# Kernel tuning notes

Hardware: AMD Instinct MI355X
Metric: run time of the kernel (lower is better)

Reference implementation:

```python
import math
import jax, jax.numpy as jnp
from jax import lax

D_MODEL = 1024
BATCH = 32
SEQ = 2048
DEPTH = 2
DEC_BATCH = 16
DEC_SEQ = 64
PAST_LEN = 2048

CHUNK = 64
N_META = 16
RMS_EPS = 1e-6
SSD_HEADS = 16
SSD_HEAD_DIM = 64
SSD_GROUPS = 2
SSD_HPG = SSD_HEADS // SSD_GROUPS
SSD_STATE = 64
SSD_WIDTH = SSD_HEADS * SSD_HEAD_DIM
CONV_W = 4
CONV_DIM = SSD_WIDTH + 2 * SSD_GROUPS * SSD_STATE
S5_WIDTH = D_MODEL // 2
S5_GROUP_CH = 16
S5_GROUPS = S5_WIDTH // S5_GROUP_CH
S5_STATE = 64
SB_HEADS = 8
SB_HEAD_DIM = 64
SB_WIDTH = SB_HEADS * SB_HEAD_DIM
SB_BLOCK = 128
SB_SCALE = 1.0 / math.sqrt(SB_HEAD_DIM)
N_BRANCH = 3
D_FF = 4 * D_MODEL
OFF_Z = 0
OFF_XBC = OFF_Z + SSD_WIDTH
OFF_DT = OFF_XBC + CONV_DIM
OFF_U = OFF_DT + SSD_HEADS
OFF_Q = OFF_U + S5_WIDTH
OFF_K = OFF_Q + SB_WIDTH
OFF_V = OFF_K + SB_WIDTH
OFF_GATE = OFF_V + SB_WIDTH
IN_COLS = OFF_GATE + N_BRANCH * D_MODEL


def rmsnorm(x, g):
    xf = x.astype(jnp.float32)
    return (xf * lax.rsqrt(jnp.mean(xf * xf, axis=-1, keepdims=True) + RMS_EPS)).astype(x.dtype) * g


def causal_dwconv(x, hist, w, b):
    xp = jnp.concatenate([hist.astype(x.dtype), x], axis=1)
    T = x.shape[1]
    y = b
    for k in range(CONV_W):
        y = y + xp[:, k:k + T] * w[k]
    return y, xp[:, -(CONV_W - 1):]


def ssd_scan(x, dt, a, bm, cm, s0):
    bsz, T = x.shape[:2]
    nc = T // CHUNK
    blk = lambda t: t.reshape((bsz, nc, CHUNK) + t.shape[2:])
    x, dt, bm, cm = blk(x), blk(dt), blk(bm), blk(cm)
    a_cum = jnp.cumsum(dt * a, axis=2)
    seg = a_cum[:, :, :, None] - a_cum[:, :, None]
    causal = jnp.tril(jnp.ones((CHUNK, CHUNK), bool))[:, :, None, None]
    decay = jnp.exp(jnp.where(causal, seg, -jnp.inf))
    cb = jnp.einsum('bcign,bcjgn->bcijg', cm, bm)
    y_diag = jnp.einsum('bcijgh,bcjghp->bcighp', cb[..., None] * decay * dt[:, :, None], x)
    to_end = jnp.exp(a_cum[:, :, -1:] - a_cum) * dt
    blk_states = jnp.einsum('bcjgn,bcjgh,bcjghp->bcghpn', bm, to_end, x)
    blk_decay = jnp.exp(a_cum[:, :, -1])

    def step(s, inp):
        dec, st = inp
        return dec[..., None, None] * s + st, s

    s_final, s_in = lax.scan(step, s0.astype(jnp.float32),
                             (jnp.moveaxis(blk_decay, 1, 0), jnp.moveaxis(blk_states, 1, 0)))
    s_in = jnp.moveaxis(s_in, 0, 1)
    y_off = jnp.einsum('bcign,bcghpn,bcigh->bcighp', cm, s_in, jnp.exp(a_cum))
    return (y_diag + y_off).reshape((bsz, T) + x.shape[3:]), s_final


def ssd_branch(h, w_z, w_xbc, w_dt, conv_hist, s0, conv_w, conv_b, dt_bias, a_log, d_skip, norm_w, front):
    bsz, T, _ = h.shape
    z = h @ w_z
    xbc, conv_new = causal_dwconv(h @ w_xbc, conv_hist, conv_w, conv_b)
    xbc = jax.nn.silu(xbc)
    n_bc = SSD_GROUPS * SSD_STATE
    xs = xbc[..., :SSD_WIDTH].reshape(bsz, T, SSD_GROUPS, SSD_HPG, SSD_HEAD_DIM)
    bm = xbc[..., SSD_WIDTH:SSD_WIDTH + n_bc].reshape(bsz, T, SSD_GROUPS, SSD_STATE)
    cm = xbc[..., SSD_WIDTH + n_bc:].reshape(bsz, T, SSD_GROUPS, SSD_STATE)
    dt = jax.nn.softplus((h @ w_dt + dt_bias).astype(jnp.float32)).reshape(bsz, T, SSD_GROUPS, SSD_HPG)
    a = -jnp.exp(a_log.astype(jnp.float32)).reshape(SSD_GROUPS, SSD_HPG)
    back = (-(front + T)) % CHUNK
    pad = lambda t: jnp.pad(t, [(0, 0), (front, back)] + [(0, 0)] * (t.ndim - 2))
    y, s_new = ssd_scan(pad(xs), pad(dt), a, pad(bm), pad(cm), s0)
    y = y[:, front:front + T] + d_skip.reshape(SSD_GROUPS, SSD_HPG)[:, :, None] * xs
    y = y.reshape(bsz, T, SSD_WIDTH) * jax.nn.silu(z)
    gw = SSD_WIDTH // SSD_GROUPS
    y = rmsnorm(y.reshape(bsz, T, SSD_GROUPS, gw), norm_w.reshape(SSD_GROUPS, gw)).reshape(bsz, T, SSD_WIDTH)
    return y.astype(h.dtype), conv_new, s_new


def _complex_affine_combine(e1, e2):
    ar1, ai1, br1, bi1 = e1
    ar2, ai2, br2, bi2 = e2
    return (ar1 * ar2 - ai1 * ai2, ar1 * ai2 + ai1 * ar2,
            ar2 * br1 - ai2 * bi1 + br2, ar2 * bi1 + ai2 * br1 + bi2)


def s5_branch(u, s_re0, s_im0, lam_re, lam_im, log_step, b_re, b_im, c_re, c_im, d_skip):
    f32 = jnp.float32
    bsz, T, _ = u.shape
    ug = u.reshape(bsz, T, S5_GROUPS, S5_GROUP_CH).astype(f32)
    lr, li = lam_re.astype(f32), lam_im.astype(f32)
    step = jnp.exp(log_step.astype(f32))[:, None]
    mag = jnp.exp(lr * step)
    ab_re, ab_im = mag * jnp.cos(li * step), mag * jnp.sin(li * step)
    den = lr * lr + li * li
    nr = ab_re - 1.0
    f_re = (nr * lr + ab_im * li) / den
    f_im = (ab_im * lr - nr * li) / den
    br, bi = b_re.astype(f32), b_im.astype(f32)
    bb_re = f_re[..., None] * br - f_im[..., None] * bi
    bb_im = f_re[..., None] * bi + f_im[..., None] * br
    bu_re = jnp.einsum('btgh,gph->btgp', ug, bb_re)
    bu_im = jnp.einsum('btgh,gph->btgp', ug, bb_im)
    sr, si = s_re0.astype(f32), s_im0.astype(f32)
    bu_re = bu_re.at[:, 0].add(ab_re * sr - ab_im * si)
    bu_im = bu_im.at[:, 0].add(ab_re * si + ab_im * sr)
    a_re = jnp.broadcast_to(ab_re, (1, T) + ab_re.shape)
    a_im = jnp.broadcast_to(ab_im, (1, T) + ab_im.shape)
    _, _, x_re, x_im = lax.associative_scan(_complex_affine_combine, (a_re, a_im, bu_re, bu_im), axis=1)
    y = (jnp.einsum('btgp,ghp->btgh', x_re, c_re.astype(f32))
         - jnp.einsum('btgp,ghp->btgh', x_im, c_im.astype(f32)) + d_skip * ug)
    return y.reshape(bsz, T, S5_WIDTH).astype(u.dtype), x_re[:, -1], x_im[:, -1]


def stick_breaking(q, k, v):
    tq, tk = q.shape[1], k.shape[1]
    n_hist = tk - tq
    outs = []
    for start in range(0, tq, SB_BLOCK):
        end = min(start + SB_BLOCK, tq)
        kend = n_hist + end
        z = jnp.einsum('bqhd,bkhd->bhqk', q[:, start:end], k[:, :kend]).astype(jnp.float32) * SB_SCALE
        q_pos = n_hist + jnp.arange(start, end)
        k_pos = jnp.arange(kend)
        mask = k_pos[None, :] < q_pos[:, None]
        log_keep = jnp.where(mask, jax.nn.log_sigmoid(-z), 0.0)
        later = lax.cumsum(log_keep, axis=3, reverse=True) - log_keep
        w = jnp.where(mask, jnp.exp(jax.nn.log_sigmoid(z) + later), 0.0)
        outs.append(jnp.einsum('bhqk,bkhd->bqhd', w.astype(v.dtype), v[:, :kend]))
    return jnp.concatenate(outs, axis=1)


def trunk_layer(x, k_hist, v_hist, conv_hist, ssd_s0, s5_re0, s5_im0, front, lp):
    bsz, T, _ = x.shape
    w_in = lp['w_in']
    col = lambda off, n: w_in[:, off:off + n]
    h = rmsnorm(x, lp['norm_mix'])
    y_a, conv_new, ssd_new = ssd_branch(h, col(OFF_Z, SSD_WIDTH), col(OFF_XBC, CONV_DIM), col(OFF_DT, SSD_HEADS),
                                        conv_hist, ssd_s0, lp['conv_w'], lp['conv_b'], lp['dt_bias'],
                                        lp['a_log'], lp['d_ssd'], lp['norm_ssd'], front)
    y_b, s5_re, s5_im = s5_branch(h @ col(OFF_U, S5_WIDTH), s5_re0, s5_im0, lp['lam_re'], lp['lam_im'],
                                  lp['log_step'], lp['b_re'], lp['b_im'], lp['c_re'], lp['c_im'], lp['d_s5'])
    glu = jax.nn.gelu(y_b) @ lp['w_glu']
    out_b = glu[..., :D_MODEL] * jax.nn.sigmoid(glu[..., D_MODEL:])
    heads = lambda t: t.reshape(bsz, T, SB_HEADS, SB_HEAD_DIM)
    q = rmsnorm(heads(h @ col(OFF_Q, SB_WIDTH)), lp['q_norm'])
    k = rmsnorm(heads(h @ col(OFF_K, SB_WIDTH)), lp['k_norm'])
    v = heads(h @ col(OFF_V, SB_WIDTH))
    o_c = stick_breaking(q, jnp.concatenate([k_hist.astype(k.dtype), k], axis=1),
                         jnp.concatenate([v_hist.astype(v.dtype), v], axis=1))
    gates = jax.nn.sigmoid(h @ col(OFF_GATE, N_BRANCH * D_MODEL)).reshape(bsz, T, N_BRANCH, D_MODEL)
    mix = (gates[:, :, 0] * (y_a @ lp['w_lift_a']) + gates[:, :, 1] * out_b
           + gates[:, :, 2] * (o_c.reshape(bsz, T, SB_WIDTH) @ lp['w_lift_c']))
    x = x + mix @ lp['w_out']
    h2 = rmsnorm(x, lp['norm_ffn'])
    x = x + jnp.square(jax.nn.relu(h2 @ lp['w_up'])) @ lp['w_down']
    return x, k, v, conv_new, ssd_new, s5_re, s5_im


def setup_inputs(seed: int = 0) -> dict:
    key = jax.random.key(seed)
    ks = jax.random.split(key, 40)
    f32 = jnp.float32
    L = DEPTH

    def nrm(i, shape, scale):
        return jax.random.normal(ks[i], shape, f32) * scale

    def unif(i, shape, lo, hi):
        return jax.random.uniform(ks[i], shape, f32, lo, hi)

    dt0 = jnp.exp(unif(13, (L, SSD_HEADS), math.log(1e-3), math.log(1e-1)))
    n = jnp.arange(S5_STATE, dtype=f32)
    return {
        'x_prompt': nrm(0, (BATCH, SEQ, D_MODEL), 1.0),
        'x_sample': nrm(1, (DEC_BATCH, DEC_SEQ, D_MODEL), 1.0),
        'cache_k': nrm(2, (L, DEC_BATCH, PAST_LEN, SB_HEADS, SB_HEAD_DIM), 1.0),
        'cache_v': nrm(3, (L, DEC_BATCH, PAST_LEN, SB_HEADS, SB_HEAD_DIM), 1.0),
        'state_conv': nrm(4, (L, DEC_BATCH, CONV_W - 1, CONV_DIM), 1.0),
        'state_ssd': nrm(5, (L, DEC_BATCH, SSD_GROUPS, SSD_HPG, SSD_HEAD_DIM, SSD_STATE), 0.1),
        'state_s5_re': nrm(6, (L, DEC_BATCH, S5_GROUPS, S5_STATE), 0.1),
        'state_s5_im': nrm(7, (L, DEC_BATCH, S5_GROUPS, S5_STATE), 0.1),
        'meta_tokens': nrm(8, (N_META, D_MODEL), 1.0),
        'norm_mix': 1.0 + nrm(9, (L, D_MODEL), 0.02),
        'w_in': nrm(10, (L, D_MODEL, IN_COLS), D_MODEL ** -0.5),
        'conv_w': nrm(11, (L, CONV_W, CONV_DIM), CONV_W ** -0.5),
        'conv_b': nrm(12, (L, CONV_DIM), 0.01),
        'dt_bias': dt0 + jnp.log(-jnp.expm1(-dt0)),
        'a_log': jnp.log(unif(14, (L, SSD_HEADS), 1.0, 16.0)),
        'd_ssd': 1.0 + nrm(15, (L, SSD_HEADS), 0.02),
        'norm_ssd': 1.0 + nrm(16, (L, SSD_WIDTH), 0.02),
# ... rest of the reference not shown
```

## Files before the change

kernel.hip:

```cpp
#include <hip/hip_runtime.h>
#include <hip/hip_cooperative_groups.h>
#include <cstdio>
#include <cstdint>
namespace cg = cooperative_groups;

#ifndef MULTI_LAUNCH
#define MULTI_LAUNCH 0
#endif

typedef unsigned short bf16_t;
typedef short bf16x8 __attribute__((ext_vector_type(8)));
typedef float f32x4 __attribute__((ext_vector_type(4)));
typedef unsigned u32x4 __attribute__((ext_vector_type(4)));
typedef unsigned u32x2 __attribute__((ext_vector_type(2)));
#define LAS __attribute__((address_space(3)))

constexpr int D = 1024, NROWS = 67072, NS0 = 65536, NM0 = 66560;
constexpr int TP = 2064, TS = 64, NB_P = 32, NB_S = 16, PAST = 2048;
constexpr int IN_COLS = 7440, N1 = 7680;
constexpr int SSQ_SLOTS = NM0 + 32 * 32;
constexpr float EPS = 1e-6f;
constexpr size_t O_YP = 0, O_YS = 67108864ull, O_KP = O_YS + 1048576ull, SZ_KP = 2ull * 32 * 2064 * 512, O_VP = O_KP + SZ_KP,
                 O_CONVP = O_VP + SZ_KP, O_SSDP = O_CONVP + 2ull * 32 * 3 * 1280, O_S5RP = O_SSDP + 2ull * 32 * 16 * 4096, O_S5IP = O_S5RP + 2ull * 32 * 2048,
                 O_KS = O_S5IP + 2ull * 32 * 2048, O_VS = O_KS + 2ull * 16 * 64 * 512, O_CONVS = O_VS + 2ull * 16 * 64 * 512, O_SSDS = O_CONVS + 2ull * 16 * 3 * 1280,
// ... 206 lines not shown
                        rs = rsqrtf(ss * (1.f / 64.f) + EPS); }
                    if (seg == 0) { bf16_t* rp = Q + (size_t)row * 512 + head * 64 + 4 * fq;
#pragma unroll
                        for (int bj = 0; bj < 2; ++bj)
#pragma unroll
                            for (int n = 0; n < 2; ++n) { const f32x4 v = acc[ai][bj][m][n] * rs * wv[bj][n]; u32x2 o; o[0] = pk2(v[0], v[1]); o[1] = pk2(v[2], v[3]); *(u32x2*)(rp + 32 * bj + 16 * n) = o; }
                    } else { float* rp = out + k_off(layer, row) + (seg == 2 ? (row >= NS0 && row < NM0 ? (O_VS - O_KS) : (O_VP - O_KP)) : 0) + head * 64 + 4 * fq;
#pragma unroll
                        for (int bj = 0; bj < 2; ++bj)
#pragma unroll
                            for (int n = 0; n < 2; ++n) { const f32x4 v = acc[ai][bj][m][n] * rs * wv[bj][n]; *(f32x4*)(rp + 32 * bj + 16 * n) = v; } } }
        } else {
            if (wc == 0) {
#pragma unroll
                for (int ai = 0; ai < 2; ++ai)
#pragma unroll
                    for (int m = 0; m < 4; ++m) *(f32x4*)(DT + (size_t)(rowb + ai * 128 + m * 16) * 16 + 4 * fq) = acc[ai][0][m][0];
            }
        }
    }
};
struct EpiGlu {
    bf16_t* OB;
    __device__ __forceinline__ void operator()(const f32x4 (&acc)[2][2][4][2], const Unit& u, int wr, int wc, int fr, int fq) const {
        const int rowb = u.pm * 256 + wr * 64 + fr, colb = u.pn * 128 + wc * 32 + fq * 4;
#pragma unroll
        for (int ai = 0; ai < 2; ++ai)
#pragma unroll
            for (int m = 0; m < 4; ++m) { bf16_t* rp = OB + (size_t)(rowb + ai * 128 + m * 16) * 1024 + colb;
#pragma unroll
                for (int n = 0; n < 2; ++n) { const f32x4 a = acc[ai][0][m][n], g = acc[ai][1][m][n];
                    u32x2 o; o[0] = pk2(a[0] * sigmoidf_(g[0]), a[1] * sigmoidf_(g[1])); o[1] = pk2(a[2] * sigmoidf_(g[2]), a[3] * sigmoidf_(g[3])); *(u32x2*)(rp + n * 16) = o; } }
    }
};
struct EpiMix {
    bf16_t* R; const bf16_t* G; const bf16_t* OB; int accum;
    __device__ __forceinline__ void operator()(const f32x4 (&acc)[2][2][4][2], const Unit& u, int wr, int wc, int fr, int fq) const {
        const int rowb = u.pm * 256 + wr * 64 + fr, colb = u.pn * 256 + wc * 32 + fq * 4;
#pragma unroll
        for (int ai = 0; ai < 2; ++ai)
#pragma unroll
            for (int m = 0; m < 4; ++m) { const int row = rowb + ai * 128 + m * 16;
#pragma unroll
                for (int bj = 0; bj < 2; ++bj)
#pragma unroll
                    for (int n = 0; n < 2; ++n) { const int col = colb + bj * 128 + n * 16; f32x4 v = acc[ai][bj][m][n];
                        const u32x2 gw = *(const u32x2*)(G + (size_t)row * 3072 + col);
                        v = v * (f32x4){lo_f(gw[0]), hi_f(gw[0]), lo_f(gw[1]), hi_f(gw[1])};
                        if (OB) { const u32x2 g1 = *(const u32x2*)(G + (size_t)row * 3072 + 1024 + col), ob = *(const u32x2*)(OB + (size_t)row * 1024 + col);
                            v = v + (f32x4){lo_f(g1[0]), hi_f(g1[0]), lo_f(g1[1]), hi_f(g1[1])} * (f32x4){lo_f(ob[0]), hi_f(ob[0]), lo_f(ob[1]), hi_f(ob[1])}; }
                        bf16_t* rp = R + (size_t)row * 1024 + col;
                        if (accum) { const u32x2 rw = ld_l2_u32x2(rp); v = v + (f32x4){lo_f(rw[0]), hi_f(rw[0]), lo_f(rw[1]), hi_f(rw[1])}; }
                        u32x2 o; o[0] = pk2(v[0], v[1]); o[1] = pk2(v[2], v[3]); *(u32x2*)rp = o; } }
    }
};
struct EpiRes {
    float* out; float* xmeta;
    __device__ __forceinline__ void operator()(const f32x4 (&acc)[2][2][4][2], const Unit& u, int wr, int wc, int fr, int fq) const {
        const int rowb = u.pm * 256 + wr * 64 + fr, colb = u.pn * 256 + wc * 32 + fq * 4;
        float* base = (u.pm * 256 < NM0) ? out : xmeta - (size_t)NM0 * 1024;
#pragma unroll
        for (int ai = 0; ai < 2; ++ai)
#pragma unroll
            for (int m = 0; m < 4; ++m) { float* rp = base + (size_t)(rowb + ai * 128 + m * 16) * 1024 + colb;
#pragma unroll
                for (int bj = 0; bj < 2; ++bj)
#pragma unroll
                    for (int n = 0; n < 2; ++n) { f32x4* q = (f32x4*)(rp + bj * 128 + n * 16); *q = *q + acc[ai][bj][m][n]; } }
    }
};
struct EpiUp {
    bf16_t* ACT;
    __device__ __forceinline__ void operator()(const f32x4 (&acc)[2][2][4][2], const Unit& u, int wr, int wc, int fr, int fq) const {
        const int rowb = u.pm * 256 + wr * 64 + fr, colb = u.pn * 256 + wc * 32 + fq * 4;
#pragma unroll
        for (int ai = 0; ai < 2; ++ai)
#pragma unroll
            for (int m = 0; m < 4; ++m) { bf16_t* rp = ACT + (size_t)(rowb + ai * 128 + m * 16) * 4096 + colb;
#pragma unroll
                for (int bj = 0; bj < 2; ++bj)
#pragma unroll
                    for (int n = 0; n < 2; ++n) { f32x4 v = acc[ai][bj][m][n];
#pragma unroll
                        for (int j = 0; j < 4; ++j) { const float r = fmaxf(v[j], 0.f); v[j] = r * r; }
                        u32x2 o; o[0] = pk2(v[0], v[1]); o[1] = pk2(v[2], v[3]); *(u32x2*)(rp + bj * 128 + n * 16) = o; } }
    }
};

__device__ __forceinline__ int col_in(int n) {
    if (n < 2304) return n;
    if (n < 2816) return n + 16;
    if (n < 4352) { const int w0 = n - 2816, seg = w0 >> 9, w = w0 & 511, tile = w >> 8, ct = w & 255, bj = ct >> 7, wc = (ct >> 5) & 3, ww = ct & 31;
        return 2832 + seg * 512 + (tile * 4 + wc) * 64 + 32 * bj + ww; }
    if (n < 7424) return n + 16;
    if (n < 7440) return 2304 + (n - 7424);
    return -1;
}
template <int MAP>
__device__ __forceinline__ void prep_w(bf16_t* dst, const float* src, int K, int N, int ld, const float* scale, size_t gtid, size_t gsz) {
    const size_t items = (size_t)(K / 8) * N;
    for (size_t it = gtid; it < items; it += gsz) {
        const int n = (int)(it % N), k8 = (int)(it / N);
        const int c = MAP == 1 ? col_in(n) : (MAP == 2 ? (((n >> 7) & 1) * 1024 + (n >> 8) * 128 + (n & 127)) : n);
        float v[8];
#pragma unroll
        for (int kk = 0; kk < 8; ++kk) { const int k = k8 * 8 + kk; float x = (c >= 0) ? src[(size_t)k * ld + c] : 0.f; if (scale) x *= scale[k]; v[kk] = x; }
        u32x4 o; o[0] = pk2(v[0], v[1]); o[1] = pk2(v[2], v[3]); o[2] = pk2(v[4], v[5]); o[3] = pk2(v[6], v[7]);
        *(u32x4*)(dst + (size_t)n * K + k8 * 8) = o;
    }
}
__device__ __forceinline__ void rmsnorm_rows(CPar p, const float* g, int from_inputs) {
    const int lane = ltid() & 63, gw = lbid() * 8 + (ltid() >> 6), ngw = lgdim() * 8;
    bf16_t* HB = (bf16_t*)(p->ws + WS_HB);
    f32x4 gv[4];
#pragma unroll
    for (int j = 0; j < 4; ++j) gv[j] = *(const f32x4*)(g + lane * 4 + 256 * j);
    for (int r = gw; r < NROWS; r += ngw) {
        float* xl = xloc(p, r);
        const float* src = xl;
        if (from_inputs) src = r < NS0 ? p->in[I_XP] + (size_t)r * 1024 : (r < NM0 ? p->in[I_XS] + (size_t)(r - NS0) * 1024 : p->in[I_META] + (size_t)((r - NM0) & 15) * 1024);
        f32x4 v[4]; float s = 0.f;
#pragma unroll
        for (int j = 0; j < 4; ++j) { v[j] = *(const f32x4*)(src + lane * 4 + 256 * j); s += (v[j][0] * v[j][0] + v[j][1] * v[j][1]) + (v[j][2] * v[j][2] + v[j][3] * v[j][3]); }
        const float rstd = rsqrtf(wave_sum(s) * (1.f / 1024.f) + EPS);
#pragma unroll
        for (int j = 0; j < 4; ++j) { if (from_inputs) *(f32x4*)(xl + lane * 4 + 256 * j) = v[j];
            const f32x4 h = v[j] * rstd * gv[j]; u32x2 o; o[0] = pk2(h[0], h[1]); o[1] = pk2(h[2], h[3]); *(u32x2*)(HB + (size_t)r * 1024 + lane * 4 + 256 * j) = o; }
    }
}
__device__ __forceinline__ void ssd_norm_rows(CPar p) {
    const int lane = ltid() & 63, gw = lbid() * 8 + (ltid() >> 6), ngw = lgdim() * 8;
    bf16_t* Z = (bf16_t*)(p->ws + WS_Z);
    for (int r = gw; r < NROWS; r += ngw) {
#pragma unroll
        for (int j = 0; j < 2; ++j) { u32x4* zp = (u32x4*)(Z + (size_t)r * 1024 + j * 512 + lane * 8); const u32x4 w = *zp;
            float f[8] = {lo_f(w[0]), hi_f(w[0]), lo_f(w[1]), hi_f(w[1]), lo_f(w[2]), hi_f(w[2]), lo_f(w[3]), hi_f(w[3])};
            float ss = 0.f;
#pragma unroll
            for (int i = 0; i < 8; ++i) ss += f[i] * f[i];
            const float rs = rsqrtf(wave_sum(ss) * (1.f / 512.f) + EPS);
            u32x4 o; o[0] = pk2(f[0] * rs, f[1] * rs); o[1] = pk2(f[2] * rs, f[3] * rs); o[2] = pk2(f[4] * rs, f[5] * rs); o[3] = pk2(f[6] * rs, f[7] * rs); *zp = o; }
    }
}
__device__ __forceinline__ void phase_prep(CPar p, int l) {
    const size_t gtid = (size_t)lbid() * 512 + ltid(), gsz = (size_t)lgdim() * 512;
    unsigned char* ws = p->ws;
    prep_w<1>((bf16_t*)(ws + W_BT1), p->in[I_WIN] + (size_t)l * 1024 * IN_COLS, 1024, N1, IN_COLS, nullptr, gtid, gsz);
    prep_w<2>((bf16_t*)(ws + W_GLU), p->in[I_WGLU] + (size_t)l * 512 * 2048, 512, 2048, 2048, nullptr, gtid, gsz);
    prep_w<0>((bf16_t*)(ws + W_LA), p->in[I_WLA] + (size_t)l * 1024 * 1024, 1024, 1024, 1024, p->in[I_NSSD] + l * 1024, gtid, gsz);
    prep_w<0>((bf16_t*)(ws + W_LC), p->in[I_WLC] + (size_t)l * 512 * 1024, 512, 1024, 1024, nullptr, gtid, gsz);
    prep_w<0>((bf16_t*)(ws + W_OUT), p->in[I_WOUT] + (size_t)l * 1024 * 1024, 1024, 1024, 1024, nullptr, gtid, gsz);
    prep_w<0>((bf16_t*)(ws + W_UP), p->in[I_WUP] + (size_t)l * 1024 * 4096, 1024, 4096, 4096, nullptr, gtid, gsz);
    prep_w<0>((bf16_t*)(ws + W_DOWN), p->in[I_WDOWN] + (size_t)l * 4096 * 1024, 4096, 1024, 1024, nullptr, gtid, gsz);
    if (lbid() == 0 && ltid() < 16) ((unsigned*)(ws + WS_CTR))[ltid()] = 0u;
    rmsnorm_rows(p, p->in[I_NMIX] + l * 1024, l == 0);
}

__device__ __forceinline__ bf16_t f2bf_(float v) { return (bf16_t)(pk2(v, v) & 0xffffu); }
__device__ __forceinline__ void ssd_item(CPar p, int l, int item, float* sm) {
    const int tid = ltid(), lane = tid & 63, wave = __builtin_amdgcn_readfirstlane(tid >> 6), rb = wave >> 1, chh = wave & 1, fr = lane & 15, fq = lane >> 4;
    const int s = item < 512 ? (item >> 4) : 32 + ((item - 512) >> 4), h = item & 15, g = h >> 3;
    const bool prompt = s < 32; const int b = prompt ? s : s - 32, T = prompt ? TP : TS;
    constexpr int LB = 72;
    bf16_t *Cb = (bf16_t*)sm, *Bb = Cb + 64 * LB, *XT = Bb + 64 * LB, *WB = XT + 64 * LB, *Mb = WB + 64 * LB, *Sb = Mb + 64 * LB;
    float *sRaw = (float*)(Sb + 64 * LB), *sW = sRaw + 67 * 192, *sdtA = sW + 5 * 192, *sacA = sdtA + 33 * 64, *sw = sacA + 33 * 64;
    const bf16_t* XBC = (const bf16_t*)(p->ws + WS_XBC); bf16_t* Z = (bf16_t*)(p->ws + WS_Z);
    const float* DT = (const float*)(p->ws + WS_DT);
    const float* cw = p->in[I_CONVW] + (size_t)l * 4 * 1280; const float* cb = p->in[I_CONVB] + (size_t)l * 1280;
    const float* hist = p->in[I_SCONV] + (size_t)(l * 16 + b) * 3 * 1280;
    const float dtb = p->in[I_DTB][l * 16 + h], aneg = -__expf(p->in[I_ALOG][l * 16 + h]), dsk = p->in[I_DSSD][l * 16 + h];
    float* sout = prompt ? p->out + O_SSDP + ((size_t)(l * 32 + b) * 16 + h) * 4096 : p->out + O_SSDS + ((size_t)(l * 16 + b) * 16 + h) * 4096;
    for (int i = tid; i < 5 * 192; i += 512) { const int k = i / 192, ch = i - k * 192; const int col = ch < 64 ? h * 64 + ch : (ch < 128 ? 1024 + g * 64 + (ch - 64) : 1152 + g * 64 + (ch - 128));
        sW[i] = k < 4 ? cw[k * 1280 + col] : cb[col]; }
    f32x4 accS[2];
#pragma unroll
    for (int c2 = 0; c2 < 2; ++c2)
#pragma unroll
        for (int r = 0; r < 4; ++r) { const int pp = rb * 16 + fq * 4 + r, n = chh * 32 + c2 * 16 + fr;
            const float v = prompt ? 0.f : p->in[I_SSSD][((size_t)(l * 16 + b) * 16 + h) * 4096 + pp * 64 + n]; accS[c2][r] = v; Sb[pp * LB + n] = f2bf_(v); }
    const int nch = (T + 63) >> 6;
    { const int wv = tid >> 6, ln = tid & 63; float xv[5];
#pragma unroll
        for (int r = 0; r < 5; ++r) { const int c = wv + 8 * r, t = c * 64 + ln; xv[r] = (c < nch && t < T) ? DT[(size_t)row_of(s, t) * 16 + h] + dtb : -1e30f; }
#pragma unroll
        for (int r = 0; r < 5; ++r) { const int c = wv + 8 * r;
            if (c < nch) { const float x = xv[r]; const float dtv = x < -1e29f ? 0.f : (x > 20.f ? x : log1pf(__expf(x))); float cs = dtv * aneg;
#pragma unroll
                for (int o = 1; o < 64; o <<= 1) { const float nb = __shfl_up(cs, o); if (ln >= o) cs += nb; }
                sdtA[c * 64 + ln] = dtv; sacA[c * 64 + ln] = cs; } } }
    u32x4 pf[4];
#define SSD_ISSUE(cc) do { _Pragma("unroll") for (int it4 = 0; it4 < 4; ++it4) { const int pi = tid + it4 * 512; pf[it4] = (u32x4){0u, 0u, 0u, 0u}; \
        if (pi < 67 * 24) { const int rl = pi / 24, pc = pi - rl * 24, seg = pc >> 3, q8 = pc & 7, tt = (cc) * 64 - 3 + rl; \
            const int col = (seg == 0 ? h * 64 : (seg == 1 ? 1024 + g * 64 : 1152 + g * 64)) + q8 * 8; \
            if (tt >= 0 && tt < T) pf[it4] = *(const u32x4*)(XBC + (size_t)row_of(s, tt) * 1280 + col); } } } while (0)
#define SSD_FRAG(P, r0, ks) (*(const bf16x8*)((P) + ((r0) + fr) * LB + (ks) * 32 + fq * 8))
    SSD_ISSUE(0);
#pragma unroll 1
    for (int c = 0; c < nch; ++c) {
        const int t0 = c * 64; const float* sdt = sdtA + t0; const float* sac = sacA + t0;
        __syncthreads();
#pragma unroll
        for (int it4 = 0; it4 < 4; ++it4) { const int pi = tid + it4 * 512;
            if (pi < 67 * 24) { const int rl = pi / 24, pc = pi - rl * 24, seg = pc >> 3, q8 = pc & 7, tt = t0 - 3 + rl;
                const u32x4 w = pf[it4];
                f32x4 f0 = {lo_f(w[0]), hi_f(w[0]), lo_f(w[1]), hi_f(w[1])}, f1 = {lo_f(w[2]), hi_f(w[2]), lo_f(w[3]), hi_f(w[3])};
                if (tt < 0 && !prompt) { const int col = (seg == 0 ? h * 64 : (seg == 1 ? 1024 + g * 64 : 1152 + g * 64)) + q8 * 8; const float* hp = hist + (3 + tt) * 1280 + col; f0 = *(const f32x4*)hp; f1 = *(const f32x4*)(hp + 4); }
                float* dp = sRaw + rl * 192 + seg * 64 + q8 * 8; *(f32x4*)dp = f0; *(f32x4*)(dp + 4) = f1; } }
        if (tid < 64) sw[tid] = __expf(sac[63] - sac[tid]) * sdt[tid];
        if (c + 1 < nch) SSD_ISSUE(c + 1);
        __syncthreads();
#pragma unroll 4
        for (int idx = tid; idx < 64 * 192; idx += 512) {
            const int tl = idx / 192, ch = idx - tl * 192, t = t0 + tl;
            float v = 0.f;
            if (t < T) { v = sW[4 * 192 + ch];
#pragma unroll
                for (int k = 0; k < 4; ++k) v += sRaw[(tl + k) * 192 + ch] * sW[k * 192 + ch];
                v = siluf_(v); }
            const int cc = ch & 63;
            if (ch < 64) XT[cc * LB + tl] = f2bf_(v);
            else if (ch < 128) { Bb[tl * LB + cc] = f2bf_(v); WB[cc * LB + tl] = f2bf_(v * sw[tl]); }
            else Cb[tl * LB + cc] = f2bf_(v);
        }
        __syncthreads();
        f32x4 acc2[2];
        { const bf16x8 aC0 = SSD_FRAG(Cb, rb * 16, 0), aC1 = SSD_FRAG(Cb, rb * 16, 1);
#pragma unroll
            for (int c2 = 0; c2 < 2; ++c2) { const int j0 = chh * 32 + c2 * 16;
                f32x4 m = {0.f, 0.f, 0.f, 0.f};
                if (j0 <= rb * 16 + 15) { m = __builtin_amdgcn_mfma_f32_16x16x32_bf16(aC0, SSD_FRAG(Bb, j0, 0), m, 0, 0, 0); m = __builtin_amdgcn_mfma_f32_16x16x32_bf16(aC1, SSD_FRAG(Bb, j0, 1), m, 0, 0, 0); }
                const int j = j0 + fr; const float acj = sac[j], dtj = sdt[j];
#pragma unroll
                for (int r = 0; r < 4; ++r) { const int tl = rb * 16 + fq * 4 + r; Mb[tl * LB + j] = f2bf_(j <= tl ? m[r] * __expf(sac[tl] - acj) * dtj : 0.f); }
                f32x4 y = {0.f, 0.f, 0.f, 0.f};
                y = __builtin_amdgcn_mfma_f32_16x16x32_bf16(aC0, SSD_FRAG(Sb, j0, 0), y, 0, 0, 0); y = __builtin_amdgcn_mfma_f32_16x16x32_bf16(aC1, SSD_FRAG(Sb, j0, 1), y, 0, 0, 0);
#pragma unroll
                for (int r = 0; r < 4; ++r) y[r] *= __expf(sac[rb * 16 + fq * 4 + r]);
                acc2[c2] = y; }
            const bf16x8 aX0 = SSD_FRAG(XT, rb * 16, 0), aX1 = SSD_FRAG(XT, rb * 16, 1); const float eL = __expf(sac[63]);
#pragma unroll
            for (int c2 = 0; c2 < 2; ++c2) { const int n0 = chh * 32 + c2 * 16; f32x4 sv = accS[c2] * eL;
                sv = __builtin_amdgcn_mfma_f32_16x16x32_bf16(aX0, SSD_FRAG(WB, n0, 0), sv, 0, 0, 0); sv = __builtin_amdgcn_mfma_f32_16x16x32_bf16(aX1, SSD_FRAG(WB, n0, 1), sv, 0, 0, 0); accS[c2] = sv; } }
        __syncthreads();
        { const bf16x8 aM0 = SSD_FRAG(Mb, rb * 16, 0), aM1 = SSD_FRAG(Mb, rb * 16, 1);
#pragma unroll
            for (int c2 = 0; c2 < 2; ++c2) { const int p0 = chh * 32 + c2 * 16, pp = p0 + fr; f32x4 y = acc2[c2];
                y = __builtin_amdgcn_mfma_f32_16x16x32_bf16(aM0, SSD_FRAG(XT, p0, 0), y, 0, 0, 0); y = __builtin_amdgcn_mfma_f32_16x16x32_bf16(aM1, SSD_FRAG(XT, p0, 1), y, 0, 0, 0);
#pragma unroll
                for (int r = 0; r < 4; ++r) { const int tl = rb * 16 + fq * 4 + r, t = t0 + tl;
                    if (t < T) { bf16_t* zp = Z + (size_t)row_of(s, t) * 1024 + h * 64 + pp; const float yy = (y[r] + dsk * bf2f(XT[pp * LB + tl])) * siluf_(bf2f(*zp)); *zp = f2bf_(yy); } } }
#pragma unroll
            for (int c2 = 0; c2 < 2; ++c2)
#pragma unroll
                for (int r = 0; r < 4; ++r) Sb[(rb * 16 + fq * 4 + r) * LB + chh * 32 + c2 * 16 + fr] = f2bf_(accS[c2][r]); }
    }
    __syncthreads();
#pragma unroll
    for (int c2 = 0; c2 < 2; ++c2)
#pragma unroll
        for (int r = 0; r < 4; ++r) sout[(rb * 16 + fq * 4 + r) * 64 + chh * 32 + c2 * 16 + fr] = accS[c2][r];
    float* cout_ = prompt ? p->out + O_CONVP + (size_t)(l * 32 + b) * 3 * 1280 : p->out + O_CONVS + (size_t)(l * 16 + b) * 3 * 1280;
    for (int idx = tid; idx < 3 * 192; idx += 512) { const int k = idx / 192, ch = idx - k * 192;
        if (ch >= 64 && (h & 7) != 0) continue;
        const int col = ch < 64 ? h * 64 + ch : (ch < 128 ? 1024 + g * 64 + (ch - 64) : 1152 + g * 64 + (ch - 128));
        cout_[k * 1280 + col] = bf2f(XBC[(size_t)row_of(s, T - 3 + k) * 1280 + col]); }
    __syncthreads();
#undef SSD_ISSUE
#undef SSD_FRAG
}

__device__ __forceinline__ void s5_item(CPar p, int l, int s, int g, float* wl) {
    const int lane = ltid() & 63, fr = lane & 15, fq = lane >> 4;
    const bool prompt = s < 32; const int b = prompt ? s : s - 32, T = prompt ? TP : TS, nblk = T >> 4;
    constexpr int LBX = 136;
    bf16_t* Xb = (bf16_t*)wl;
    bf16_t* U = (bf16_t*)(p->ws + WS_U);
    const int gp = (l * 32 + g) * 64 + lane;
    const float lr = p->in[I_LRE][gp], li = p->in[I_LIM][gp], step = expf(p->in[I_LSTEP][l * 32 + g]);
    float sn, cs; sincos_red((double)li * (double)step, sn, cs);
    const float mag = expf(lr * step), ab_re = mag * cs, ab_im = mag * sn;
    const float den = lr * lr + li * li, nr = ab_re - 1.f, f_re = (nr * lr + ab_im * li) / den, f_im = (ab_im * lr - nr * li) / den;
    float bbr[16], bbi[16];
#pragma unroll
    for (int hh = 0; hh < 16; ++hh) { const float br = p->in[I_BRE][(size_t)gp * 16 + hh], bi = p->in[I_BIM][(size_t)gp * 16 + hh]; bbr[hh] = f_re * br - f_im * bi; bbi[hh] = f_re * bi + f_im * br; }
    bf16x8 cfrag[4];
#pragma unroll
    for (int ks = 0; ks < 4; ++ks) { const int k0 = ks * 32 + fq * 8; const bool im = k0 >= 64;
        const float* cp = (im ? p->in[I_CIM] : p->in[I_CRE]) + ((size_t)(l * 32 + g) * 16 + fr) * 64 + (k0 & 63);
        const f32x4 c0 = *(const f32x4*)cp, c1 = *(const f32x4*)(cp + 4); const float sg = im ? -1.f : 1.f;
        u32x4 w; w[0] = pk2(sg * c0[0], sg * c0[1]); w[1] = pk2(sg * c0[2], sg * c0[3]); w[2] = pk2(sg * c1[0], sg * c1[1]); w[3] = pk2(sg * c1[2], sg * c1[3]);
        cfrag[ks] = __builtin_bit_cast(bf16x8, w); }
    float xr = prompt ? 0.f : p->in[I_S5R][(size_t)(l * 16 + b) * 2048 + g * 64 + lane], xi = prompt ? 0.f : p->in[I_S5I][(size_t)(l * 16 + b) * 2048 + g * 64 + lane];
    const float dsk = p->in[I_DS5][(size_t)(l * 32 + g) * 16 + fr];
    u32x4 ua = {0, 0, 0, 0}, ub = {0, 0, 0, 0};
    { const int r0 = row_of(s, 0); if (lane < 16) { const u32x4* up = (const u32x4*)(U + (size_t)(r0 + lane) * 512 + g * 16); ua = up[0]; ub = up[1]; } }
    for (int blk = 0; blk < nblk; ++blk) {
        const int r0 = row_of(s, blk * 16);
        const u32x4 ca = ua, cbv = ub;
        if (blk + 1 < nblk && lane < 16) { const int r1 = row_of(s, blk * 16 + 16); const u32x4* up = (const u32x4*)(U + (size_t)(r1 + lane) * 512 + g * 16); ua = up[0]; ub = up[1]; }
#pragma unroll
        for (int i = 0; i < 16; ++i) {
            float bur = 0.f, bui = 0.f;
#pragma unroll
            for (int w = 0; w < 8; ++w) { const unsigned word = (unsigned)__builtin_amdgcn_readlane((int)(w < 4 ? ca[w] : cbv[w - 4]), i);
                const float u0 = lo_f(word), u1 = hi_f(word);
                bur += bbr[2 * w] * u0 + bbr[2 * w + 1] * u1; bui += bbi[2 * w] * u0 + bbi[2 * w + 1] * u1; }
            const float nxr = ab_re * xr - ab_im * xi + bur, nxi = ab_re * xi + ab_im * xr + bui; xr = nxr; xi = nxi;
            Xb[i * LBX + lane] = f2bf_(xr); Xb[i * LBX + 64 + lane] = f2bf_(xi);
        }
        __builtin_amdgcn_wave_barrier(); asm volatile("s_waitcnt lgkmcnt(0)" ::: "memory");
        f32x4 y = {0.f, 0.f, 0.f, 0.f};
#pragma unroll
        for (int ks = 0; ks < 4; ++ks) y = __builtin_amdgcn_mfma_f32_16x16x32_bf16(*(const bf16x8*)(Xb + fr * LBX + ks * 32 + fq * 8), cfrag[ks], y, 0, 0, 0);
#pragma unroll
        for (int r = 0; r < 4; ++r) { bf16_t* up = U + (size_t)(r0 + fq * 4 + r) * 512 + g * 16 + fr; *up = f2bf_(geluf_(y[r] + dsk * bf2f(*up))); }
        __builtin_amdgcn_wave_barrier(); asm volatile("s_waitcnt lgkmcnt(0)" ::: "memory");
    }
    float* ore = prompt ? p->out + O_S5RP + (size_t)(l * 32 + b) * 2048 : p->out + O_S5RS + (size_t)(l * 16 + b) * 2048;
    float* oim = prompt ? p->out + O_S5IP + (size_t)(l * 32 + b) * 2048 : p->out + O_S5IS + (size_t)(l * 16 + b) * 2048;
    ore[g * 64 + lane] = xr; oim[g * 64 + lane] = xi;
}

typedef __bf16 bf2_t __attribute__((ext_vector_type(2)));
__device__ __forceinline__ float dot2bf(unsigned a, unsigned b, float c) { return __builtin_amdgcn_fdot2_f32_bf16(__builtin_bit_cast(bf2_t, a), __builtin_bit_cast(bf2_t, b), c, false); }
__device__ __forceinline__ void attn_item(CPar p, int l, int item, float* wl) {
    const int lane = ltid() & 63;
    int s, h, qt;
    if (item < 8448) { s = item / 264; const int rem = item - s * 264; h = rem / 33; qt = rem - h * 33; } else { const int it = item - 8448; s = 32 + (it >> 3); h = it & 7; qt = 0; }
    const bool prompt = s < 32; const int b = prompt ? s : s - 32, T = prompt ? TP : TS, nh = prompt ? 0 : PAST;
    const int i = qt * 64 + lane; const bool active = i < T; const int row = row_of(s, active ? i : T - 1);
    bf16_t* Q = (bf16_t*)(p->ws + WS_Q);
    unsigned* Kt = (unsigned*)wl; unsigned* Vp = Kt + 32 * 32;
    unsigned q[32]; float o[64];
    { const u32x4* qp = (const u32x4*)(Q + (size_t)row * 512 + h * 64);
#pragma unroll
        for (int e = 0; e < 8; ++e) { const u32x4 w = qp[e];
#pragma unroll
            for (int j = 0; j < 4; ++j) q[e * 4 + j] = pk2(lo_f(w[j]) * 0.125f, hi_f(w[j]) * 0.125f); } }
#pragma unroll
    for (int d = 0; d < 64; ++d) o[d] = 0.f;
    const float* kp_new = prompt ? p->out + O_KP + (size_t)(l * 32 + b) * 2064 * 512 + h * 64 : p->out + O_KS + (size_t)(l * 16 + b) * 64 * 512 + h * 64;
    const float* vp_new = prompt ? p->out + O_VP + (size_t)(l * 32 + b) * 2064 * 512 + h * 64 : p->out + O_VS + (size_t)(l * 16 + b) * 64 * 512 + h * 64;
    const float* kp_old = p->in[I_CK] + (size_t)(l * 16 + b) * 2048 * 512 + h * 64;
    const float* vp_old = p->in[I_CV] + (size_t)(l * 16 + b) * 2048 * 512 + h * 64;
    const int imax = (qt * 64 + 63 < T - 1) ? qt * 64 + 63 : T - 1;
    const int jtop = nh + imax - 1;
    float run = 0.f;
    for (int jt = jtop; jt >= 0; jt -= 32) {
#pragma unroll 4
        for (int e = 0; e < 8; ++e) { const int idx = e * 64 + lane, kr = idx >> 4, pc = idx & 15, j = jt - kr; u32x2 w = {0u, 0u};
            if (j >= 0) { const float* kp = (j < nh) ? kp_old + (size_t)j * 512 : kp_new + (size_t)(j - nh) * 512; const f32x4 f = *(const f32x4*)(kp + pc * 4); w[0] = pk2(f[0], f[1]); w[1] = pk2(f[2], f[3]); }
            *(u32x2*)(Kt + kr * 32 + pc * 2) = w; }
#pragma unroll 2
        for (int e = 0; e < 4; ++e) { const int idx = e * 64 + lane, m = idx >> 4, pc = idx & 15, j0 = jt - 2 * m, j1 = j0 - 1;
            f32x4 fa = {0.f, 0.f, 0.f, 0.f}, fb = {0.f, 0.f, 0.f, 0.f};
            if (j0 >= 0) { const float* vp = (j0 < nh) ? vp_old + (size_t)j0 * 512 : vp_new + (size_t)(j0 - nh) * 512; fa = *(const f32x4*)(vp + pc * 4); }
            if (j1 >= 0) { const float* vp = (j1 < nh) ? vp_old + (size_t)j1 * 512 : vp_new + (size_t)(j1 - nh) * 512; fb = *(const f32x4*)(vp + pc * 4); }
            u32x4 w; w[0] = pk2(fa[0], fb[0]); w[1] = pk2(fa[1], fb[1]); w[2] = pk2(fa[2], fb[2]); w[3] = pk2(fa[3], fb[3]);
            *(u32x4*)(Vp + m * 64 + pc * 4) = w; }
        __builtin_amdgcn_wave_barrier(); asm volatile("s_waitcnt vmcnt(0) lgkmcnt(0)" ::: "memory");
        const int nk = jt + 1 < 32 ? jt + 1 : 32, npair = (nk + 1) >> 1;
        for (int m = 0; m < npair; ++m) { const int j0 = jt - 2 * m, j1 = j0 - 1;
            float z0 = 0.f, z1 = 0.f;
#pragma unroll
            for (int d8 = 0; d8 < 8; ++d8) { const u32x4 k0 = *(const u32x4*)(Kt + (2 * m) * 32 + d8 * 4), k1 = *(const u32x4*)(Kt + (2 * m + 1) * 32 + d8 * 4);
#pragma unroll
                for (int c = 0; c < 4; ++c) { z0 = dot2bf(q[d8 * 4 + c], k0[c], z0); z1 = dot2bf(q[d8 * 4 + c], k1[c], z1); } }
            const bool v0 = active && (j0 < nh + i), v1 = active && (j1 >= 0) && (j1 < nh + i);
            const float e0 = __expf(-z0), ls0 = -__logf(1.f + e0);
            const float w0 = v0 ? __expf(ls0 + run) : 0.f; run += v0 ? (ls0 - z0) : 0.f;
            const float e1 = __expf(-z1), ls1 = -__logf(1.f + e1);
            const float w1 = v1 ? __expf(ls1 + run) : 0.f; run += v1 ? (ls1 - z1) : 0.f;
            const unsigned wp = pk2(w0, w1);
#pragma unroll
            for (int d4 = 0; d4 < 16; ++d4) { const u32x4 vv = *(const u32x4*)(Vp + m * 64 + d4 * 4);
#pragma unroll
                for (int c = 0; c < 4; ++c) o[d4 * 4 + c] = dot2bf(wp, vv[c], o[d4 * 4 + c]); } }
        __builtin_amdgcn_wave_barrier(); asm volatile("s_waitcnt lgkmcnt(0)" ::: "memory");
        const int fin = (!active) || (run < -50.f);
        if (__all(fin)) break;
    }
    if (active) { u32x4* op = (u32x4*)(Q + (size_t)row * 512 + h * 64);
#pragma unroll
        for (int e = 0; e < 8; ++e) { u32x4 w; w[0] = pk2(o[e * 8], o[e * 8 + 1]); w[1] = pk2(o[e * 8 + 2], o[e * 8 + 3]); w[2] = pk2(o[e * 8 + 4], o[e * 8 + 5]); w[3] = pk2(o[e * 8 + 6], o[e * 8 + 7]); op[e] = w; } }
}

__device__ __forceinline__ void phase_mixers(CPar p, int l, float* sm) {
#ifndef SKIP_SSD
    { CPar p1 = params_ptr();
#pragma unroll 1
      for (int it = lbid(); it < 768; it += lgdim()) ssd_item(p1, l, it, sm); }
#endif
    __syncthreads();
    const int wave = __builtin_amdgcn_readfirstlane(ltid() >> 6);
    float* wl = sm + wave * (68 * 64);
#ifndef SKIP_S5
    { CPar p2 = params_ptr();
    if (wave < 4) { for (int it = lbid() * 4 + wave; it < 1024; it += lgdim() * 4) s5_item(p2, l, it >> 5, it & 31, wl); }
    else if (wave < 6) { for (int it = lbid() * 2 + (wave - 4); it < 512; it += lgdim() * 2) s5_item(p2, l, 32 + (it >> 5), it & 31, wl); } }
#endif
#ifndef SKIP_ATT
    CPar p3 = params_ptr();
    unsigned* ctr = (unsigned*)(p3->ws + WS_CTR) + l;
    for (;;) {
        unsigned it = 0; if ((ltid() & 63) == 0) it = atomicAdd(ctr, 1u);
        it = (unsigned)__builtin_amdgcn_readfirstlane((int)it);
        if (it >= 8576u) break;
        attn_item(p3, l, (int)it, wl);
    }
#endif
}

__global__ __launch_bounds__(512, 2) void mega(Params pk) {
    extern __shared__ __attribute__((aligned(16))) unsigned char smem[];
    cg::grid_group grid = cg::this_grid();
    LAS unsigned char* lds = (LAS unsigned char*)smem;
    const int ph_lo = pk.ph_lo, ph_hi = pk.ph_hi;
    for (int ph = ph_lo; ph < ph_hi; ++ph) {
        if (ph > ph_lo) grid.sync();
        CPar p = params_ptr();
        unsigned char* ws = p->ws;
        bf16_t *HB = (bf16_t*)(ws + WS_HB), *Z = (bf16_t*)(ws + WS_Z), *XBC = (bf16_t*)(ws + WS_XBC), *U = (bf16_t*)(ws + WS_U), *Q = (bf16_t*)(ws + WS_Q), *G = (bf16_t*)(ws + WS_G);
        float *DT = (float*)(ws + WS_DT), *XM = (float*)(ws + WS_XMETA);
        const int l = ph / 9, sub = ph - l * 9;
        pg8::StaticOrder S;
        if (sub == 0) {
#ifndef SKIP0
            phase_prep(p, l);
#endif
        } else if (sub == 1) {
            S.init(NROWS, N1, lgdim(), lbid());
            EpiIn E{Z, XBC, U, Q, G, DT, p->out, p->in[I_QN] + l * 64, p->in[I_KN] + l * 64, l};
#ifndef SKIP1
            pg8::gemm_phase(lds, pg8::Gemm{HB, (const bf16_t*)(ws + W_BT1), NROWS, N1, 1024, 1024, 1024}, S, E);
#endif
        } else if (sub == 2) {
#ifndef SKIP2
            phase_mixers(p, l, (float*)smem);
#endif
        } else if (sub == 3) {
            ssd_norm_rows(p);
            S.init(NROWS, 2048, lgdim(), lbid());
            EpiGlu E{XBC};
            pg8::gemm_phase(lds, pg8::Gemm{U, (const bf16_t*)(ws + W_GLU), NROWS, 2048, 512, 512, 512}, S, E);
        } else if (sub == 4) {
            S.init(NROWS, 1024, lgdim(), lbid());
            for (int call = 0; call < 2; ++call) {
                EpiMix E; pg8::Gemm g;
                if (call == 0) { E = EpiMix{HB, G, XBC, 0}; g = pg8::Gemm{Z, (const bf16_t*)(ws + W_LA), NROWS, 1024, 1024, 1024, 1024}; }
                else { E = EpiMix{HB, G + 2048, nullptr, 1}; g = pg8::Gemm{Q, (const bf16_t*)(ws + W_LC), NROWS, 1024, 512, 512, 512}; }
#ifndef SKIP3
                pg8::gemm_phase(lds, g, S, E);
#endif
            }
        } else if (sub == 5) {
            S.init(NROWS, 1024, lgdim(), lbid());
            EpiRes E{p->out, XM};
#ifndef SKIP4
            pg8::gemm_phase(lds, pg8::Gemm{HB, (const bf16_t*)(ws + W_OUT), NROWS, 1024, 1024, 1024, 1024}, S, E);
#endif
        } else if (sub == 6) {
            rmsnorm_rows(p, p->in[I_NFFN] + l * 1024, 0);
        } else if (sub == 7) {
            S.init(NROWS, 4096, lgdim(), lbid());
            EpiUp E{(bf16_t*)(ws + WS_ACT)};
#ifndef SKIP6
            pg8::gemm_phase(lds, pg8::Gemm{HB, (const bf16_t*)(ws + W_UP), NROWS, 4096, 1024, 1024, 1024}, S, E);
#endif
        } else {
            S.init(NROWS, 1024, lgdim(), lbid());
            EpiRes E{p->out, XM};
#ifndef SKIP7
            pg8::gemm_phase(lds, pg8::Gemm{(const bf16_t*)(ws + WS_ACT), (const bf16_t*)(ws + W_DOWN), NROWS, 1024, 4096, 4096, 4096}, S, E);
#endif
        }
    }
}

extern "C" void kernel_launch(void* const* d_in, const int* in_sizes, int n_in, void* d_out, int out_size, void* d_ws, size_t ws_size, hipStream_t stream) {
    static int grid = 0;
    if (grid == 0) {
        if (n_in != 34 || (size_t)out_size != O_END || ws_size < WS_END) { fprintf(stderr, "kernel_launch: unexpected shapes n_in %d out %d ws %zu (need %zu)\n", n_in, out_size, ws_size, (size_t)WS_END); grid = -1; return; }
        int dev = 0, cus = 0, per_cu = 0;
        hipGetDevice(&dev); hipDeviceGetAttribute(&cus, hipDeviceAttributeMultiprocessorCount, dev);
        if (hipFuncSetAttribute((const void*)mega, hipFuncAttributeMaxDynamicSharedMemorySize, LDS_BYTES) != hipSuccess) { fprintf(stderr, "kernel_launch: hipFuncSetAttribute failed\n"); grid = -1; return; }
        if (hipOccupancyMaxActiveBlocksPerMultiprocessor(&per_cu, (const void*)mega, 512, LDS_BYTES) != hipSuccess || per_cu < 1) { fprintf(stderr, "kernel_launch: occupancy query says %d\n", per_cu); per_cu = 1; }
        (void)hipGetLastError();
        grid = cus * per_cu;
    }
    if (grid < 0) return;
    Params p{};
    for (int i = 0; i < 34; ++i) p.in[i] = (const float*)d_in[i];
    p.out = (float*)d_out; p.ws = (unsigned char*)d_ws;
#if MULTI_LAUNCH
    for (int ph = 0; ph < 18; ++ph) { p.ph_lo = ph; p.ph_hi = ph + 1; hipLaunchKernelGGL(mega, dim3(grid), dim3(512), LDS_BYTES, stream, p); }
#else
    p.ph_lo = 0; p.ph_hi = 18;
    void* args[] = {&p};
    hipError_t e = hipLaunchCooperativeKernel((const void*)mega, dim3(grid), dim3(512), args, LDS_BYTES, stream);
    if (e != hipSuccess) fprintf(stderr, "cooperative launch failed: %s (grid %d)\n", hipGetErrorString(e), grid);
#endif
}
```

Measured before the change: 11.02 ms.

## Replace cooperative grid.sync with hierarchical per-XCD atomic barrier

Replaces most grid-wide syncs in the persistent megakernel with a two-level barrier: blocks first arrive on a per-XCD counter, then one leader per XCD arrives on a top-level counter and releases its local group through a generation word. This is meant to cut cross-die atomic traffic and barrier latency across the phases. Counter and barrier words are now zeroed with host memsets before launch instead of inside the prep phase. It adds spin-with-timeout logic and depends on correct fence ordering. It also reuses the WS_SSQ workspace region for barrier state, which could collide with other uses of that region.

```diff
diff --git a/kernel.hip b/kernel.hip
--- a/kernel.hip
+++ b/kernel.hip
@@ -382,7 +382,6 @@
     prep_w<0>((bf16_t*)(ws + W_OUT), p->in[I_WOUT] + (size_t)l * 1024 * 1024, 1024, 1024, 1024, nullptr, gtid, gsz);
     prep_w<0>((bf16_t*)(ws + W_UP), p->in[I_WUP] + (size_t)l * 1024 * 4096, 1024, 4096, 4096, nullptr, gtid, gsz);
     prep_w<0>((bf16_t*)(ws + W_DOWN), p->in[I_WDOWN] + (size_t)l * 4096 * 1024, 4096, 1024, 1024, nullptr, gtid, gsz);
-    if (lbid() == 0 && ltid() < 16) ((unsigned*)(ws + WS_CTR))[ltid()] = 0u;
     rmsnorm_rows(p, p->in[I_NMIX] + l * 1024, l == 0);
 }
 
@@ -641,13 +640,84 @@
 #endif
 }
 
+#define XB_TMO      128
+#define XB_XCNT(j)  (256  + 64 * (j))
+#define XB_XSUB(j)  (1280 + 64 * (j))
+#define XB_XGEN(j)  (2304 + 64 * (j))
+#define XB_TOP      3328
+#define XB_TOPGEN   3392
+#define XCD_BAR_WORDS 3456
+#define XB_SPIN_CAP (1u << 18)
+
+__device__ __forceinline__ unsigned xb_ld(unsigned* p)              { return __hip_atomic_load(p, __ATOMIC_RELAXED, __HIP_MEMORY_SCOPE_AGENT); }
+__device__ __forceinline__ unsigned xb_add(unsigned* p, unsigned v) { return __hip_atomic_fetch_add(p, v, __ATOMIC_RELAXED, __HIP_MEMORY_SCOPE_AGENT); }
+__device__ __forceinline__ unsigned xb_xcc_id() { return (unsigned)__builtin_amdgcn_s_getreg((3 << 11) | 20) & 0xFu; }
+#define XB_SPIN(cond, bar) do { unsigned _sp = 0; while (cond) { __builtin_amdgcn_s_sleep(1); \
+    if ((++_sp & 255u) == 0u) { if (xb_ld(&(bar)[XB_TMO])) break; if (_sp > XB_SPIN_CAP) { atomicAdd(&(bar)[XB_TMO], 1u); break; } } } } while (0)
+
+struct XcdBarrier {
+    unsigned* bar; unsigned x;
+    volatile LAS unsigned* st;
+};
+
+__device__ __forceinline__ XcdBarrier xcd_barrier_post(unsigned* bar, volatile LAS unsigned* st) {
+    XcdBarrier b; b.bar = bar; b.x = xb_xcc_id(); b.st = st;
+    if (threadIdx.x == 0) (void)xb_add(&bar[XB_XCNT(b.x)], 1u);
+    return b;
+}
+__device__ __forceinline__ void xcd_barrier_complete(unsigned* bar, unsigned x, unsigned& nloc, unsigned& nx) {
+    const unsigned G = gridDim.x * gridDim.y * gridDim.z;
+    unsigned sum, cnt, mine, sp = 0u;
+    for (;;) {
+        sum = 0u; cnt = 0u; mine = 0u;
+#pragma unroll
+        for (unsigned j = 0; j < 16; ++j) { const unsigned c = xb_ld(&bar[XB_XCNT(j)]); sum += c; cnt += (c > 0u) ? 1u : 0u; mine = (j == x) ? c : mine; }
+        if (sum == G) break;
+        __builtin_amdgcn_s_sleep(1);
+        if ((++sp & 255u) == 0u) { if (xb_ld(&bar[XB_TMO])) break; if (sp > XB_SPIN_CAP) { atomicAdd(&bar[XB_TMO], 1u); break; } }
+    }
+    nloc = mine > 0u ? mine : 1u; nx = cnt > 0u ? cnt : 1u;
+}
+
+__device__ __forceinline__ void xcd_barrier(const XcdBarrier& b) {
+    asm volatile("s_waitcnt vmcnt(0)" ::: "memory");
+    __syncthreads();
+    if (threadIdx.x == 0) {
+        unsigned* bar = b.bar;
+        __builtin_amdgcn_s_waitcnt(0);
+        unsigned nloc = b.st[0], nx = b.st[1];
+        if (nloc == 0u) { xcd_barrier_complete(bar, b.x, nloc, nx); b.st[0] = nloc; b.st[1] = nx; }
+        const unsigned old = xb_add(&bar[XB_XSUB(b.x)], 1u);
+        const unsigned gen = old / nloc;
+        if (old + 1u == (gen + 1u) * nloc) {
+            __builtin_amdgcn_fence(__ATOMIC_RELEASE, "agent");
+            asm volatile("s_waitcnt vmcnt(0)" ::: "memory");
+            const unsigned og = xb_add(&bar[XB_TOP], 1u);
+            const unsigned tg = og / nx;
+            if (og + 1u == (tg + 1u) * nx) xb_add(&bar[XB_TOPGEN], 1u);
+            else XB_SPIN(xb_ld(&bar[XB_TOPGEN]) == tg, bar);
+            __builtin_amdgcn_fence(__ATOMIC_ACQUIRE, "agent");
+            xb_add(&bar[XB_XGEN(b.x)], 1u);
+            asm volatile("s_waitcnt vmcnt(0)" ::: "memory");
+        } else {
+            XB_SPIN(xb_ld(&bar[XB_XGEN(b.x)]) == gen, bar);
+            __builtin_amdgcn_fence(__ATOMIC_ACQUIRE, "agent");
+            asm volatile("s_waitcnt vmcnt(0)" ::: "memory");
+        }
+    }
+    __syncthreads();
+}
 __global__ __launch_bounds__(512, 2) void mega(Params pk) {
     extern __shared__ __attribute__((aligned(16))) unsigned char smem[];
     cg::grid_group grid = cg::this_grid();
     LAS unsigned char* lds = (LAS unsigned char*)smem;
     const int ph_lo = pk.ph_lo, ph_hi = pk.ph_hi;
+    volatile LAS unsigned* xst = (volatile LAS unsigned*)(lds + (LDS_BYTES - 16));
+    if (threadIdx.x == 0) { xst[0] = 0u; xst[1] = 0u; }
+    const XcdBarrier xb = xcd_barrier_post((unsigned*)(pk.ws + WS_SSQ), xst);
     for (int ph = ph_lo; ph < ph_hi; ++ph) {
-        if (ph > ph_lo) grid.sync();
+        if (ph == ph_lo + 1) grid.sync();
+        else if (ph > ph_lo + 1) xcd_barrier(xb);
         CPar p = params_ptr();
         unsigned char* ws = p->ws;
         bf16_t *HB = (bf16_t*)(ws + WS_HB), *Z = (bf16_t*)(ws + WS_Z), *XBC = (bf16_t*)(ws + WS_XBC), *U = (bf16_t*)(ws + WS_U), *Q = (bf16_t*)(ws + WS_Q), *G = (bf16_t*)(ws + WS_G);
@@ -719,6 +789,7 @@
         grid = cus * per_cu;
     }
     if (grid < 0) return;
+    if (hipMemsetAsync((char*)d_ws + WS_CTR, 0, 4096, stream) != hipSuccess || hipMemsetAsync((char*)d_ws + WS_SSQ, 0, XCD_BAR_WORDS * 4, stream) != hipSuccess) { fprintf(stderr, "kernel_launch: memset failed\n"); return; }
     Params p{};
     for (int i = 0; i < 34; ++i) p.in[i] = (const float*)d_in[i];
     p.out = (float*)d_out; p.ws = (unsigned char*)d_ws;
```

Result: no change. 10.81 ms (-1.9%).
